# Performance work log

Measured on AMD Instinct MI355X. Metric: run time of the kernel, lower is better.

The kernel has to match this reference:

```python
"""Hybrid autoregressive decoder trunk, 4 layers, pre-RMSNorm, plain residual adds.

Even layers: one combined input projection feeds two parallel mixers whose columns
partition the projection output:
  A: chunked gMLP spatial gating (chunks of 128 positions, causal 128x128 mixing per
     channel group),
  B: MoBA block-sparse attention (key blocks of 256, per-query top-3 fully-past blocks
     chosen by q . mean(k), plus the causal own block; selected blocks gathered).
Odd layers: mixer C, LongNet-style dilated sliding-window attention with
(window, dilation) = (128,1), (512,4), (2048,16); the three outputs per head are merged
with weights proportional to their softmax denominators.
Every branch also gets a SiLU gate path of its own width (Mamba-block style) from the
same input projection; gated branch outputs are concatenated into one output projection.
No positional encoding (NoPE). Final RMSNorm.

Inputs:  x (BATCH, SEQ, D_MODEL) float32 plus parameters (see setup_inputs).
Output:  (BATCH, SEQ, D_MODEL).
"""
import jax, jax.numpy as jnp
from jax import lax

D_MODEL = 1024
BATCH = 16
SEQ = 4096
DEPTH = 4

A_WIDTH = D_MODEL // 2
A_GROUPS = 4
A_GROUP_CH = A_WIDTH // A_GROUPS
A_CHUNK = 128
B_HEAD_DIM = 64
B_HEADS = (D_MODEL // 2) // B_HEAD_DIM
B_WIDTH = B_HEADS * B_HEAD_DIM
MOBA_BLOCK = 256
MOBA_TOPK = 3
MOBA_Q_CHUNK = 8
C_HEAD_DIM = 64
C_HEADS = D_MODEL // C_HEAD_DIM
C_WIDTH = C_HEADS * C_HEAD_DIM
DILATED_CONFIGS = ((128, 1), (512, 4), (2048, 16))
DIL_BLOCK = 128
EVEN_IN = 3 * A_WIDTH + 4 * B_WIDTH
EVEN_MIX = A_WIDTH + B_WIDTH
ODD_IN = 4 * C_WIDTH
N_EVEN = (DEPTH + 1) // 2
N_ODD = DEPTH // 2
NORM_EPS = 1e-6


def rms_norm(x, g):
    xf = x.astype(jnp.float32)
    y = xf * lax.rsqrt(jnp.mean(xf * xf, axis=-1, keepdims=True) + NORM_EPS)
    return (y * g.astype(jnp.float32)).astype(x.dtype)


def layer_norm(x, g, b):
    xf = x.astype(jnp.float32)
    mu = jnp.mean(xf, axis=-1, keepdims=True)
    xc = xf - mu
    y = xc * lax.rsqrt(jnp.mean(xc * xc, axis=-1, keepdims=True) + NORM_EPS)
    return (y * g.astype(jnp.float32) + b.astype(jnp.float32)).astype(x.dtype)


def chunked_gmlp(u, v, ln_g, ln_b, w_s, b_s):
    """u, v: (B,S,A_WIDTH); w_s: (G,T,T); b_s: (G,T). Returns u * (tril(W_s) v + b)."""
    Bn, S, _ = u.shape
    u = jax.nn.gelu(u)
    v = layer_norm(jax.nn.gelu(v), ln_g, ln_b)
    vc = v.reshape(Bn, S // A_CHUNK, A_CHUNK, A_GROUPS, A_GROUP_CH)
    w = jnp.tril(w_s).astype(v.dtype)
    mixed = jnp.einsum('gts,bnsgc->bntgc', w, vc) + b_s.T.astype(v.dtype)[None, None, :, :, None]
    return u * mixed.reshape(Bn, S, A_WIDTH)


def moba_attention(q, k, v):
    """q, k, v: (B,S,H,dh) -> (B,S,H,dh). Causal MoBA with gathered key/value blocks."""
    Bn, S, H, dh = q.shape
    Sp = -(-S // MOBA_BLOCK) * MOBA_BLOCK
    pad = ((0, 0), (0, Sp - S), (0, 0), (0, 0))
    q, k, v = [jnp.pad(t, pad).transpose(0, 2, 1, 3) for t in (q, k, v)]
    nb = Sp // MOBA_BLOCK
    topk = min(MOBA_TOPK, nb)
    scale = dh ** -0.5
    kb = k.reshape(Bn, H, nb, MOBA_BLOCK, dh)
    vb = v.reshape(Bn, H, nb, MOBA_BLOCK, dh)
    k_mean = jnp.mean(kb.astype(jnp.float32), axis=3)
    gate = jnp.einsum('bhsd,bhnd->bhsn', q.astype(jnp.float32), k_mean)
    pos = jnp.arange(Sp)
    past = jnp.arange(nb)[None, :] < (pos // MOBA_BLOCK)[:, None]
    gate = jnp.where(past[None, None], gate, -jnp.inf)
    top_val, top_idx = lax.top_k(gate, topk)
    sel_valid = jnp.isfinite(top_val)
    flat_idx = (jnp.arange(Bn)[:, None, None, None] * H
                + jnp.arange(H)[None, :, None, None]) * nb + top_idx
    kb_flat = kb.reshape(Bn * H * nb, MOBA_BLOCK, dh)
    vb_flat = vb.reshape(Bn * H * nb, MOBA_BLOCK, dh)
    Tq = MOBA_Q_CHUNK
    n_q = Sp // Tq
    q_ch = q.reshape(Bn, H, n_q, Tq, dh).transpose(2, 0, 1, 3, 4)
    idx_ch = flat_idx.reshape(Bn, H, n_q, Tq, topk).transpose(2, 0, 1, 3, 4)
    val_ch = sel_valid.reshape(Bn, H, n_q, Tq, topk).transpose(2, 0, 1, 3, 4)
    n_sel = topk * MOBA_BLOCK

    def step(args):
        qc, ic, vc_, c = args
        blk = (c * Tq) // MOBA_BLOCK
        k_sel = jnp.take(kb_flat, ic, axis=0)
        v_sel = jnp.take(vb_flat, ic, axis=0)
        k_own = lax.dynamic_slice_in_dim(k, blk * MOBA_BLOCK, MOBA_BLOCK, axis=2)
        v_own = lax.dynamic_slice_in_dim(v, blk * MOBA_BLOCK, MOBA_BLOCK, axis=2)
        l_sel = jnp.einsum('bhqd,bhqnkd->bhqnk', qc, k_sel).astype(jnp.float32) * scale
        l_sel = jnp.where(vc_[..., None], l_sel, -jnp.inf).reshape(Bn, H, Tq, n_sel)
        l_own = jnp.einsum('bhqd,bhkd->bhqk', qc, k_own).astype(jnp.float32) * scale
        qpos = c * Tq + jnp.arange(Tq)
        kpos = blk * MOBA_BLOCK + jnp.arange(MOBA_BLOCK)
        l_own = jnp.where((kpos[None, :] <= qpos[:, None])[None, None], l_own, -jnp.inf)
        p = jax.nn.softmax(jnp.concatenate([l_sel, l_own], axis=-1), axis=-1)
        p_sel = p[..., :n_sel].reshape(Bn, H, Tq, topk, MOBA_BLOCK).astype(v.dtype)
        p_own = p[..., n_sel:].astype(v.dtype)
        return (jnp.einsum('bhqnk,bhqnkd->bhqd', p_sel, v_sel)
                + jnp.einsum('bhqk,bhkd->bhqd', p_own, v_own))

    out = lax.map(step, (q_ch, idx_ch, val_ch, jnp.arange(n_q)))
    out = out.transpose(1, 0, 3, 2, 4).reshape(Bn, Sp, H, dh)
    return out[:, :S]


def dilated_window_attention(q, k, v, window, dil):
    """Each query t attends to t, t-d, ..., t-window (keys gathered by stride d).
    Implemented as a banded causal window of window//d steps on each residue-mod-d
    subsequence. Returns normalised output (B,S,H,dh) and log-denominator (B,S,H)."""
    Bn, S, H, dh = q.shape
    n_back = window // dil
    L = DIL_BLOCK
    span = dil * L
    Sp = -(-S // span) * span
    M = Sp // dil
    nb = M // L

    def to_blocks(t):
        t = jnp.pad(t, ((0, 0), (0, Sp - S), (0, 0), (0, 0)))
        return t.reshape(Bn, M, dil, H, dh).transpose(0, 2, 1, 3, 4).reshape(Bn, dil, nb, L, H, dh)

    def with_prev(t):
        prev = jnp.pad(t, ((0, 0), (0, 0), (1, 0), (0, 0), (0, 0), (0, 0)))[:, :, :-1]
        return jnp.concatenate([prev, t], axis=3)

    qb, kb, vb = to_blocks(q), to_blocks(k), to_blocks(v)
    kc, vc = with_prev(kb), with_prev(vb)
    logits = jnp.einsum('brnihd,brnjhd->brnhij', qb, kc).astype(jnp.float32) * (dh ** -0.5)
    i = jnp.arange(L)[:, None]
    j = jnp.arange(2 * L)[None, :]
    rel = L + i - j
    band = (rel >= 0) & (rel <= n_back)
    valid = band[None] & ((jnp.arange(nb)[:, None, None] > 0) | (j >= L)[None])
    logits = jnp.where(valid[None, None, :, None], logits, -jnp.inf)
    m = jnp.max(logits, axis=-1, keepdims=True)
    p = jnp.exp(logits - m)
    den = jnp.sum(p, axis=-1)
    o = jnp.einsum('brnhij,brnjhd->brnihd', p.astype(v.dtype), vc).astype(jnp.float32)
    o = o / den.transpose(0, 1, 2, 4, 3)[..., None]
    lse = (m[..., 0] + jnp.log(den)).transpose(0, 1, 2, 4, 3)
    o = o.reshape(Bn, dil, M, H, dh).transpose(0, 2, 1, 3, 4).reshape(Bn, Sp, H, dh)[:, :S]
    lse = lse.reshape(Bn, dil, M, H).transpose(0, 2, 1, 3).reshape(Bn, Sp, H)[:, :S]
    return o, lse


def dilated_mixture(q, k, v):
    outs, lses = [], []
    for window, dil in DILATED_CONFIGS:
        o, l = dilated_window_attention(q, k, v, window, dil)
        outs.append(o)
        lses.append(l)
    wts = jax.nn.softmax(jnp.stack(lses, axis=0), axis=0)
    y = jnp.einsum('gbsh,gbshd->bshd', wts, jnp.stack(outs, axis=0))
    return y.astype(q.dtype)


def even_layer(hn, w_in, w_out, ln_g, ln_b, w_s, b_s):
    Bn, S, _ = hn.shape
    z = hn @ w_in
    cuts = [A_WIDTH, 2 * A_WIDTH, 3 * A_WIDTH, 3 * A_WIDTH + B_WIDTH,
            3 * A_WIDTH + 2 * B_WIDTH, 3 * A_WIDTH + 3 * B_WIDTH]
    u, v, g_a, q, k, vv, g_b = jnp.split(z, cuts, axis=-1)
    y_a = chunked_gmlp(u, v, ln_g, ln_b, w_s, b_s) * jax.nn.silu(g_a)
    hs = (Bn, S, B_HEADS, B_HEAD_DIM)
    y_b = moba_attention(q.reshape(hs), k.reshape(hs), vv.reshape(hs)).reshape(Bn, S, B_WIDTH)
    y_b = y_b * jax.nn.silu(g_b)
    return jnp.concatenate([y_a, y_b], axis=-1) @ w_out


def odd_layer(hn, w_in, w_out):
    Bn, S, _ = hn.shape
    z = hn @ w_in
    q, k, v, g = jnp.split(z, [C_WIDTH, 2 * C_WIDTH, 3 * C_WIDTH], axis=-1)
    hs = (Bn, S, C_HEADS, C_HEAD_DIM)
    y = dilated_mixture(q.reshape(hs), k.reshape(hs), v.reshape(hs)).reshape(Bn, S, C_WIDTH)
    return (y * jax.nn.silu(g)) @ w_out


def setup_inputs(seed: int = 0) -> dict:
    key = jax.random.key(seed)
    ks = jax.random.split(key, 11)
    f32 = jnp.float32
    nrm = jax.random.normal
    return {
        "x": nrm(ks[0], (BATCH, SEQ, D_MODEL), f32),
        "norm_g": 1.0 + 0.05 * nrm(ks[1], (DEPTH, D_MODEL), f32),
        "final_norm_g": 1.0 + 0.05 * nrm(ks[2], (D_MODEL,), f32),
        "ab_w_in": nrm(ks[3], (N_EVEN, D_MODEL, EVEN_IN), f32) * D_MODEL ** -0.5,
        "ab_w_out": nrm(ks[4], (N_EVEN, EVEN_MIX, D_MODEL), f32) * EVEN_MIX ** -0.5,
        "gmlp_ln_g": 1.0 + 0.05 * nrm(ks[5], (N_EVEN, A_WIDTH), f32),
        "gmlp_ln_b": 0.02 * nrm(ks[6], (N_EVEN, A_WIDTH), f32),
        "gmlp_w_s": nrm(ks[7], (N_EVEN, A_GROUPS, A_CHUNK, A_CHUNK), f32) * A_CHUNK ** -0.5,
        "gmlp_b_s": 1.0 + 0.1 * nrm(ks[8], (N_EVEN, A_GROUPS, A_CHUNK), f32),
        "c_w_in": nrm(ks[9], (N_ODD, D_MODEL, ODD_IN), f32) * D_MODEL ** -0.5,
        "c_w_out": nrm(ks[10], (N_ODD, C_WIDTH, D_MODEL), f32) * C_WIDTH ** -0.5,
    }


def reference(x, norm_g, final_norm_g, ab_w_in, ab_w_out, gmlp_ln_g, gmlp_ln_b,
              gmlp_w_s, gmlp_b_s, c_w_in, c_w_out):
    h = x
    for layer in range(DEPTH):
        idx = layer // 2
        hn = rms_norm(h, norm_g[layer])
        if layer % 2 == 0:
            h = h + even_layer(hn, ab_w_in[idx], ab_w_out[idx], gmlp_ln_g[idx],
                               gmlp_ln_b[idx], gmlp_w_s[idx], gmlp_b_s[idx])
        else:
            h = h + odd_layer(hn, c_w_in[idx], c_w_out[idx])
    return rms_norm(h, final_norm_g)
```

## Files before the change

### kernel.hip

```cpp
#include <hip/hip_runtime.h>
#include <hip/hip_cooperative_groups.h>
#include <cstdio>
#include <cstdint>
#include <cmath>
namespace cg = cooperative_groups;
namespace pg8 {
#define PG8_LAS __attribute__((address_space(3)))
typedef unsigned short bf16_t;
typedef short bf16x8 __attribute__((ext_vector_type(8)));
typedef float f32x4 __attribute__((ext_vector_type(4)));
typedef unsigned u32x4 __attribute__((ext_vector_type(4)));
constexpr int BM = 256, BK = 64, HALF = 128, HTB = HALF * BK * 2  , STAGE_BYTES = 8 * HTB, NXCD = 8, WGM = 8;

__host__ __device__ __forceinline__ int lds_byte(int r, int c) { const int st = (r >> 4) * 2 + (c >> 5), rr = r & 15, cc = c & 31, ob = rr * 64 + cc * 2; return st * 1024 + (ob ^ (((ob >> 9) & 1) << 5)); }
__host__ __device__ __forceinline__ void stage_rc(int b, int& R, int& C) { const int st = b / 1024, sb = b % 1024, swz = sb ^ (((sb >> 9) & 1) << 5); R = (st >> 1) * 16 + swz / 64; C = (st & 1) * 32 + (swz % 64) / 2; }
__host__ __device__ __forceinline__ int perm32(int rho) { const int n = rho >> 4, i = rho & 15; return 8 * (i >> 2) + 4 * n + (i & 3); }

struct Unit { int pm, pn; };
struct Gemm { const bf16_t* A; const bf16_t* Bt; int M, N, K; };

struct StaticOrder {
    int nM, nN, nwg, G, c;
    __host__ __device__ void init(int M, int N, int G_, int c_) { nM = M / BM; nN = N / BM; nwg = nM * nN; G = G_; c = c_; }
    __host__ __device__ bool next(int i, Unit& u) const {
// ... 1061 lines not shown
    for (int r = 1; r < 16; ++r) { mta = fmaxf(mta, sa[r]); mtb = fmaxf(mtb, sb[r]); }
    mta = fmaxf(mta, __shfl_xor(mta, 32)); mtb = fmaxf(mtb, __shfl_xor(mtb, 32));
    if (__any(mta > a.m + RESCALE_THR || mtb > b.m + RESCALE_THR)) {
        const float mna_ = fmaxf(a.m, mta), mnb_ = fmaxf(b.m, mtb);
        const float fa = __builtin_amdgcn_exp2f(a.m - mna_), fb = __builtin_amdgcn_exp2f(b.m - mnb_);
        a.l *= fa; a.m = mna_; b.l *= fb; b.m = mnb_;
#pragma unroll
        for (int r = 0; r < 16; ++r) { a.o0[r] *= fa; a.o1[r] *= fa; b.o0[r] *= fb; b.o1[r] *= fb; }
    }
    const float mna = a.m, mnb = b.m;
    const f32x2_t ma2 = {mna, mna}, mb2 = {mnb, mnb}; f32x2_t acca = {0.f, 0.f}, accb = {0.f, 0.f};
#pragma unroll
    for (int r = 0; r < 16; r += 2) {
        f32x2_t va = (f32x2_t){sa[r], sa[r + 1]} - ma2, vb = (f32x2_t){sb[r], sb[r + 1]} - mb2;
        va.x = __builtin_amdgcn_exp2f(va.x); va.y = __builtin_amdgcn_exp2f(va.y); vb.x = __builtin_amdgcn_exp2f(vb.x); vb.y = __builtin_amdgcn_exp2f(vb.y);
        acca += va; accb += vb;
        sa[r] = va.x; sa[r + 1] = va.y; sb[r] = vb.x; sb[r + 1] = vb.y;
    }
    a.l += acca.x + acca.y; b.l += accb.x + accb.y;
    v4u pa0, pa1, pb0, pb1;
    pa0.x = cvtpk_s(sa[0], sa[1]); pa0.y = cvtpk_s(sa[2], sa[3]); pa0.z = cvtpk_s(sa[4], sa[5]); pa0.w = cvtpk_s(sa[6], sa[7]);
    pa1.x = cvtpk_s(sa[8], sa[9]); pa1.y = cvtpk_s(sa[10], sa[11]); pa1.z = cvtpk_s(sa[12], sa[13]); pa1.w = cvtpk_s(sa[14], sa[15]);
    pb0.x = cvtpk_s(sb[0], sb[1]); pb0.y = cvtpk_s(sb[2], sb[3]); pb0.z = cvtpk_s(sb[4], sb[5]); pb0.w = cvtpk_s(sb[6], sb[7]);
    pb1.x = cvtpk_s(sb[8], sb[9]); pb1.y = cvtpk_s(sb[10], sb[11]); pb1.z = cvtpk_s(sb[12], sb[13]); pb1.w = cvtpk_s(sb[14], sb[15]);
    const bf16x8 fa0 = __builtin_bit_cast(bf16x8, pa0), fa1 = __builtin_bit_cast(bf16x8, pa1), fb0 = __builtin_bit_cast(bf16x8, pb0), fb1 = __builtin_bit_cast(bf16x8, pb1);
    __builtin_amdgcn_sched_barrier(0); mid(); __builtin_amdgcn_sched_barrier(0);
    const int to = (4 * hi + qq) * 64 + (16 * (grp & 1) + 4 * pp) * 2;
#define VFRAG2(base, ks, d0) ({ const s16x4 lo_ = vtr((base) + to + ((2 * (ks)) * 2 + (d0)) * 512), hi_ = vtr((base) + to + ((2 * (ks) + 1) * 2 + (d0)) * 512); (bf16x8){lo_[0], lo_[1], lo_[2], lo_[3], hi_[0], hi_[1], hi_[2], hi_[3]}; })
    a.o0 = __builtin_amdgcn_mfma_f32_32x32x16_bf16(VFRAG2(vla, 0, 0), fa0, a.o0, 0, 0, 0);
    b.o0 = __builtin_amdgcn_mfma_f32_32x32x16_bf16(VFRAG2(vlb, 0, 0), fb0, b.o0, 0, 0, 0);
    a.o1 = __builtin_amdgcn_mfma_f32_32x32x16_bf16(VFRAG2(vla, 0, 1), fa0, a.o1, 0, 0, 0);
    b.o1 = __builtin_amdgcn_mfma_f32_32x32x16_bf16(VFRAG2(vlb, 0, 1), fb0, b.o1, 0, 0, 0);
    a.o0 = __builtin_amdgcn_mfma_f32_32x32x16_bf16(VFRAG2(vla, 1, 0), fa1, a.o0, 0, 0, 0);
    b.o0 = __builtin_amdgcn_mfma_f32_32x32x16_bf16(VFRAG2(vlb, 1, 0), fb1, b.o0, 0, 0, 0);
    a.o1 = __builtin_amdgcn_mfma_f32_32x32x16_bf16(VFRAG2(vla, 1, 1), fa1, a.o1, 0, 0, 0);
    b.o1 = __builtin_amdgcn_mfma_f32_32x32x16_bf16(VFRAG2(vlb, 1, 1), fb1, b.o1, 0, 0, 0);
#undef VFRAG2
}
template <int MODE>
__device__ __forceinline__ void attn_compute2(AttnSt& a, AttnSt& b, const bf16x8 (&qa)[4], const bf16x8 (&qb)[4], const TileRegs& RA, const TileRegs& RB, LAS unsigned char* wl, int lane, int dd0, int kmina, int kminb) {
    attn_stage2(RA, RB, wl, lane); attn_compute2_lds<MODE>(a, b, qa, qb, wl, lane, dd0, kmina, kminb, [] {});
}

__device__ __forceinline__ void phase_dilated_2(const Args& A, LAS unsigned char* lds, int gwv, int NGW, int wave, int lane) {
    const bf16* Z = (const bf16*)(A.ws + WS_Z); bf16* Y = (bf16*)(A.ws + WS_Y);
    LAS unsigned char* wl = lds + wave * 16384;
    const int r32 = lane & 31, hi = lane >> 5;
    for (int U = gwv; U < 16384; U += NGW) {
        const int rd = U >> 10, g2 = U & 1023, X = g2 >> 7, lp = g2 & 127;
        const int bh = 32 * X + 2 * rd + (lp >> 6), pi = lp & 63, c = pi >> 3, r16a = 2 * (pi & 7);
        const int b = bh >> 4, hh = bh & 15;
        const size_t rowbase = (size_t)b * SEQ;
        const int tqa = 512 * c + r16a + 16 * r32;
        const bf16* zqa = Z + (rowbase + tqa) * ODD_IN; const bf16* zqb = zqa + ODD_IN;
        bf16x8 qa[4], qb[4];
#pragma unroll
        for (int d0 = 0; d0 < 4; ++d0) { qa[d0] = *(const bf16x8*)(zqa + hh * 64 + 16 * d0 + 8 * hi); qb[d0] = *(const bf16x8*)(zqb + hh * 64 + 16 * d0 + 8 * hi); }
        AttnSt sa, sb; sa.o0 = f32x16{}; sa.o1 = f32x16{}; sa.m = -1e30f; sa.l = 0.f; sb.o0 = f32x16{}; sb.o1 = f32x16{}; sb.m = -1e30f; sb.l = 0.f;
        const bf16* Vh = Z + rowbase * ODD_IN + 2048 + hh * 64 + 8 * (lane & 7);
#pragma unroll 1
        for (int cfg = 0; cfg < 3; ++cfg) {
            const int dil = (cfg == 0) ? 16 : (cfg == 1) ? 4 : 1, sstep = 16 / dil, ntile = (cfg == 0) ? 5 : (cfg == 1) ? 8 : 20;
            const int rdla = r16a & (dil - 1), rdlb = (r16a + 1) & (dil - 1);
            const int mba = (512 * c + r16a - rdla) / dil - 128, mbb = (512 * c + r16a + 1 - rdlb) / dil - 128;
            const int tau0 = mbb < 0 ? (-mbb) / 32 : 0;
            const size_t vst = (size_t)dil * ODD_IN;
#pragma unroll 1
            for (int tau = tau0; tau < ntile; ++tau) {
                TileRegs RA, RB;
                { const int mv = mba + 32 * tau + (lane >> 3); const int m0_ = mv < 0 ? 0 : mv, m1_ = mv + 8 < 0 ? 0 : mv + 8, m2_ = mv + 16 < 0 ? 0 : mv + 16, m3_ = mv + 24 < 0 ? 0 : mv + 24;
                  const bf16* vb = Vh + (size_t)rdla * ODD_IN; attn_load(RA, 1024, vb + m0_ * vst, vb + m1_ * vst, vb + m2_ * vst, vb + m3_ * vst); }
                { const int mv = mbb + 32 * tau + (lane >> 3); const int m0_ = mv < 0 ? 0 : mv, m1_ = mv + 8 < 0 ? 0 : mv + 8, m2_ = mv + 16 < 0 ? 0 : mv + 16, m3_ = mv + 24 < 0 ? 0 : mv + 24;
                  const bf16* vb = Vh + (size_t)rdlb * ODD_IN; attn_load(RB, 1024, vb + m0_ * vst, vb + m1_ * vst, vb + m2_ * vst, vb + m3_ * vst); }
                attn_compute2<3>(sa, sb, qa, qb, RA, RB, wl, lane, 128 + sstep * r32 - 32 * tau, -(mba + 32 * tau), -(mbb + 32 * tau));
            }
        }
        attn_store(sa, zqa + 3072 + hh * 64, Y + (rowbase + tqa) * D + hh * 64, lane);
        attn_store(sb, zqb + 3072 + hh * 64, Y + (rowbase + tqa + 1) * D + hh * 64, lane);
    }
}


__device__ __forceinline__ void attn_state_store(const AttnSt& st, bf16* orow, float* lsep, int lane) {
    const int hi = lane >> 5;
    const float lt = st.l + __shfl_xor(st.l, 32), inv = 1.0f / lt;
#pragma unroll
    for (int d0 = 0; d0 < 2; ++d0)
#pragma unroll
        for (int pr = 0; pr < 2; ++pr) {
            v2u w2[2];
#pragma unroll
            for (int k = 0; k < 2; ++k) { const int rq = 2 * pr + k; const f32x16& o = d0 ? st.o1 : st.o0; w2[k].x = cvtpk_s(o[4 * rq + 0] * inv, o[4 * rq + 1] * inv); w2[k].y = cvtpk_s(o[4 * rq + 2] * inv, o[4 * rq + 3] * inv); }
            *(v4u*)(orow + 32 * d0 + 16 * pr + 8 * hi) = pair_to_wide(w2[0], w2[1]);
        }
    if (hi == 0) *lsep = st.m + __builtin_amdgcn_logf(lt);
}
__device__ __forceinline__ void attn_state_load(AttnSt& st, const bf16* orow, const float* lsep, int lane) {
    const int hi = lane >> 5;
#pragma unroll
    for (int d0 = 0; d0 < 2; ++d0)
#pragma unroll
        for (int pr = 0; pr < 2; ++pr) {
            const v4u w = *(const v4u*)(orow + 32 * d0 + 16 * pr + 8 * hi); v2u g2[2]; wide_to_pair(w, g2[0], g2[1]);
            f32x16& o = d0 ? st.o1 : st.o0;
#pragma unroll
            for (int k = 0; k < 2; ++k) { const int rq = 2 * pr + k; o[4 * rq + 0] = bf_lo(g2[k].x); o[4 * rq + 1] = bf_hi(g2[k].x); o[4 * rq + 2] = bf_lo(g2[k].y); o[4 * rq + 3] = bf_hi(g2[k].y); }
        }
    st.m = *lsep; st.l = hi ? 0.f : 1.f;
}
__device__ __forceinline__ void attn_state_store_lds(const AttnSt& st, LAS unsigned char* ex, int p, int lane) {
    const int hi = lane >> 5, sw = (p & 7) ^ ((p >> 4) & 7);
    const float lt = st.l + __shfl_xor(st.l, 32), inv = 1.0f / lt;
#pragma unroll
    for (int d0 = 0; d0 < 2; ++d0)
#pragma unroll
        for (int pr = 0; pr < 2; ++pr) {
            v2u w2[2];
#pragma unroll
            for (int k = 0; k < 2; ++k) { const int rq = 2 * pr + k; const f32x16& o = d0 ? st.o1 : st.o0; w2[k].x = cvtpk_s(o[4 * rq + 0] * inv, o[4 * rq + 1] * inv); w2[k].y = cvtpk_s(o[4 * rq + 2] * inv, o[4 * rq + 3] * inv); }
            *(LAS v4u*)(ex + p * 128 + (((4 * d0 + 2 * pr + hi) ^ sw) << 4)) = pair_to_wide(w2[0], w2[1]);
        }
    if (hi == 0) *(LAS float*)(ex + 65536 + 4 * p) = st.m + __builtin_amdgcn_logf(lt);
}
__device__ __forceinline__ void attn_state_load_lds(AttnSt& st, const LAS unsigned char* ex, int p, int lane) {
    const int hi = lane >> 5, sw = (p & 7) ^ ((p >> 4) & 7);
#pragma unroll
    for (int d0 = 0; d0 < 2; ++d0)
#pragma unroll
        for (int pr = 0; pr < 2; ++pr) {
            const v4u w = *(const LAS v4u*)(ex + p * 128 + (((4 * d0 + 2 * pr + hi) ^ sw) << 4)); v2u g2[2]; wide_to_pair(w, g2[0], g2[1]);
            f32x16& o = d0 ? st.o1 : st.o0;
#pragma unroll
            for (int k = 0; k < 2; ++k) { const int rq = 2 * pr + k; o[4 * rq + 0] = bf_lo(g2[k].x); o[4 * rq + 1] = bf_hi(g2[k].x); o[4 * rq + 2] = bf_lo(g2[k].y); o[4 * rq + 3] = bf_hi(g2[k].y); }
        }
    st.m = *(const LAS float*)(ex + 65536 + 4 * p); st.l = hi ? 0.f : 1.f;
}

__device__ __forceinline__ void phase_dilated_3(const Args& A, LAS unsigned char* lds, int G, int vcu, int wave, int lane) {
    const bf16* Z = (const bf16*)(A.ws + WS_Z); bf16* Y = (bf16*)(A.ws + WS_Y);
    bf16* EX = (bf16*)A.out; float* LSE = A.out + (size_t)32 * 1024 * 1024;
    LAS unsigned char* wl = lds + wave * 16384;
    const int r32 = lane & 31, hi = lane >> 5;
    for (int U = vcu; U < 2048; U += G) {
        const int c = U >> 8, bh = U & 255, b = bh >> 4, hh = bh & 15, T0 = 512 * c;
        const size_t rowbase = (size_t)b * SEQ;
        const bf16* Vh = Z + rowbase * ODD_IN + 2048 + hh * 64 + 8 * (lane & 7);
        {
            const int r16a = 2 * wave, pa = r16a + 16 * r32;
            bf16x8 qa[4], qb[4];
            { const bf16* zqa = Z + (rowbase + T0 + pa) * ODD_IN + hh * 64 + 8 * hi;
#pragma unroll
              for (int d0 = 0; d0 < 4; ++d0) { qa[d0] = *(const bf16x8*)(zqa + 16 * d0); qb[d0] = *(const bf16x8*)(zqa + ODD_IN + 16 * d0); } }
            AttnSt sa, sb; sa.o0 = f32x16{}; sa.o1 = f32x16{}; sa.m = -1e30f; sa.l = 0.f; sb.o0 = f32x16{}; sb.o1 = f32x16{}; sb.m = -1e30f; sb.l = 0.f;
#define P1_PARAMS(ti) const int dil_ = (ti) < 5 ? 16 : 4, tau_ = (ti) < 5 ? (ti) : (ti) - 5; const int rdla_ = r16a & (dil_ - 1), rdlb_ = (r16a + 1) & (dil_ - 1); const int mba_ = (T0 + r16a - rdla_) / dil_ - 128 + 32 * tau_
#define P1_ADDR(ti) P1_PARAMS(ti); const size_t vst_ = (size_t)dil_ * ODD_IN; const int mv = mba_ + (lane >> 3); const int m0_ = mv < 0 ? 0 : mv, m1_ = mv + 8 < 0 ? 0 : mv + 8, m2_ = mv + 16 < 0 ? 0 : mv + 16, m3_ = mv + 24 < 0 ? 0 : mv + 24; \
                const bf16* va_ = Vh + (size_t)rdla_ * ODD_IN; const bf16* vb_ = Vh + (size_t)rdlb_ * ODD_IN
#define P1_LOADK(ti) do { P1_ADDR(ti); attn_load_k(RA, 1024, va_ + m0_ * vst_, va_ + m1_ * vst_, va_ + m2_ * vst_, va_ + m3_ * vst_); attn_load_k(RB, 1024, vb_ + m0_ * vst_, vb_ + m1_ * vst_, vb_ + m2_ * vst_, vb_ + m3_ * vst_); } while (0)
#define P1_LOADV(ti) do { P1_ADDR(ti); attn_load_v(RA, va_ + m0_ * vst_, va_ + m1_ * vst_, va_ + m2_ * vst_, va_ + m3_ * vst_); attn_load_v(RB, vb_ + m0_ * vst_, vb_ + m1_ * vst_, vb_ + m2_ * vst_, vb_ + m3_ * vst_); } while (0)
#pragma unroll 1
            for (int ti = 0; ti < 13; ++ti) {
                { P1_PARAMS(ti); if (mba_ + 31 < 0) continue; }
                TileRegs RA, RB;
                P1_LOADK(ti);
                P1_PARAMS(ti);
                attn_compute2_kv<3>(sa, sb, qa, qb, RA, RB, wl, lane, 128 + (16 / dil_) * r32 - 32 * tau_, -mba_, -mba_, [&] { P1_LOADV(ti); }, [] {});
            }
#undef P1_ADDR
#undef P1_LOADK
#undef P1_LOADV
#undef P1_PARAMS
            __syncthreads();
            attn_state_store_lds(sa, lds, pa, lane);
            attn_state_store_lds(sb, lds, pa + 1, lane);
        }
        {
            const int pa = 64 * wave + r32, pb = pa + 32;
            bf16x8 qa[4], qb[4];
            { const bf16* zqa = Z + (rowbase + T0 + pa) * ODD_IN + hh * 64 + 8 * hi;
#pragma unroll
              for (int d0 = 0; d0 < 4; ++d0) { qa[d0] = *(const bf16x8*)(zqa + 16 * d0); qb[d0] = *(const bf16x8*)(zqa + (size_t)32 * ODD_IN + 16 * d0); } }
            __syncthreads();
            AttnSt sa, sb;
            attn_state_load_lds(sa, lds, pa, lane);
            attn_state_load_lds(sb, lds, pb, lane);
            __syncthreads();
            v2u gga[2][4], ggb[2][4];
            { const bf16* zg = Z + (rowbase + T0 + pa) * ODD_IN + 3072 + hh * 64; attn_gate_load(gga, zg, lane); attn_gate_load(ggb, zg + (size_t)32 * ODD_IN, lane); }
            const int mba = T0 + 64 * wave - 128, mbb = mba + 32;
            const size_t vst = (size_t)ODD_IN;
#define P2_ADDR(tau) const int mva = mba + 32 * (tau) + (lane >> 3), mvb = mva + 32; \
                const int a0_ = mva < 0 ? 0 : mva, a1_ = mva + 8 < 0 ? 0 : mva + 8, a2_ = mva + 16 < 0 ? 0 : mva + 16, a3_ = mva + 24 < 0 ? 0 : mva + 24; \
                const int b0_ = mvb < 0 ? 0 : mvb, b1_ = mvb + 8 < 0 ? 0 : mvb + 8, b2_ = mvb + 16 < 0 ? 0 : mvb + 16, b3_ = mvb + 24 < 0 ? 0 : mvb + 24
#define P2_LOADK(tau) do { P2_ADDR(tau); attn_load_k(RA, 1024, Vh + a0_ * vst, Vh + a1_ * vst, Vh + a2_ * vst, Vh + a3_ * vst); attn_load_k(RB, 1024, Vh + b0_ * vst, Vh + b1_ * vst, Vh + b2_ * vst, Vh + b3_ * vst); } while (0)
#define P2_LOADV(tau) do { P2_ADDR(tau); attn_load_v(RA, Vh + a0_ * vst, Vh + a1_ * vst, Vh + a2_ * vst, Vh + a3_ * vst); attn_load_v(RB, Vh + b0_ * vst, Vh + b1_ * vst, Vh + b2_ * vst, Vh + b3_ * vst); } while (0)
#pragma unroll 1
            for (int tau = 0; tau < 5; ++tau) {
                if (mbb + 32 * tau + 31 < 0) continue;
                TileRegs RA, RB;
                P2_LOADK(tau);
                attn_compute2_kv<3>(sa, sb, qa, qb, RA, RB, wl, lane, 128 + r32 - 32 * tau, -(mba + 32 * tau), -(mbb + 32 * tau), [&] { P2_LOADV(tau); }, [] {});
            }
#undef P2_ADDR
#undef P2_LOADK
#undef P2_LOADV
            { int pa2 = pa; asm volatile("" : "+v"(pa2));
              bf16* yr = Y + (rowbase + T0 + pa2) * D + hh * 64;
              attn_store_g(sa, gga, yr, lane); attn_store_g(sb, ggb, yr + (size_t)32 * D, lane); }
        }
    }
}

__device__ __forceinline__ void phase_dilated(const Args& A, LAS unsigned char* lds, int gwv, int NGW, int wave, int lane) {
    const bf16* Z = (const bf16*)(A.ws + WS_Z); bf16* Y = (bf16*)(A.ws + WS_Y);
    LAS unsigned char* vl = lds + wave * 4096;
    const int r32 = lane & 31, hi = lane >> 5;
    for (int U = gwv; U < 32768; U += NGW) {
        const int rd = U >> 11, g2 = U & 2047, X = g2 >> 8, lwv = g2 & 255;
        const int bh = 32 * X + 2 * rd + (lwv >> 7), gi = lwv & 127, c = gi >> 4, r16 = gi & 15;
        const int b = bh >> 4, hh = bh & 15;
        const size_t rowbase = (size_t)b * SEQ;
        const int tq = 512 * c + r16 + 16 * r32;
        const bf16* zq = Z + (rowbase + tq) * ODD_IN;
        bf16x8 qf[4];
#pragma unroll
        for (int d0 = 0; d0 < 4; ++d0) qf[d0] = *(const bf16x8*)(zq + hh * 64 + 16 * d0 + 8 * hi);
        AttnSt st; st.o0 = f32x16{}; st.o1 = f32x16{}; st.m = -1e30f; st.l = 0.f;
        const bf16* Kh = Z + rowbase * ODD_IN + 1024 + hh * 64; const bf16* Vh = Z + rowbase * ODD_IN + 2048 + hh * 64;
#pragma unroll 1
        for (int cfg = 0; cfg < 3; ++cfg) {
            const int dil = (cfg == 0) ? 16 : (cfg == 1) ? 4 : 1, sstep = 16 / dil, ntile = (cfg == 0) ? 5 : (cfg == 1) ? 8 : 20;
            const int rdl = r16 & (dil - 1), mbase = (512 * c + r16 - rdl) / dil - 128;
            for (int tau = 0; tau < ntile; ++tau) {
                const int m0 = mbase + 32 * tau;
                if (m0 + 31 < 0) continue;
                const int mk = m0 + r32, mkc = mk < 0 ? 0 : mk;
                const bf16* kp = Kh + (size_t)(rdl + dil * mkc) * ODD_IN + 8 * hi;
                const int mv = m0 + (lane >> 3);
                const int mv0 = mv < 0 ? 0 : mv, mv1 = mv + 8 < 0 ? 0 : mv + 8, mv2 = mv + 16 < 0 ? 0 : mv + 16, mv3 = mv + 24 < 0 ? 0 : mv + 24;
                const bf16* vb = Vh + (size_t)rdl * ODD_IN + 8 * (lane & 7); const size_t vst = (size_t)dil * ODD_IN;
                const int dd0 = 128 + sstep * r32 - 32 * tau;
                attn_tile(st, qf, kp, vb + mv0 * vst, vb + mv1 * vst, vb + mv2 * vst, vb + mv3 * vst, vl, lane, true,
                          [&](int kk) { const int dd = dd0 - kk; return dd >= 0 && dd <= 128 && (m0 + kk) >= 0; });
            }
        }
        attn_store(st, zq + 3072 + hh * 64, Y + (rowbase + tq) * D + hh * 64, lane);
    }
}
#define XB_TMO      128
#define XB_XCNT(j)  (256  + 64 * (j))
#define XB_XSUB(j)  (1280 + 64 * (j))
#define XB_XGEN(j)  (2304 + 64 * (j))
#define XB_TOP      3328
#define XB_TOPGEN   3392
#define XCD_BAR_WORDS 3456
#define XB_SPIN_CAP (1u << 18)

__device__ __forceinline__ unsigned xb_ld(unsigned* p)              { return __hip_atomic_load(p, __ATOMIC_RELAXED, __HIP_MEMORY_SCOPE_AGENT); }
__device__ __forceinline__ unsigned xb_add(unsigned* p, unsigned v) { return __hip_atomic_fetch_add(p, v, __ATOMIC_RELAXED, __HIP_MEMORY_SCOPE_AGENT); }
__device__ __forceinline__ unsigned xb_xcc_id() { return (unsigned)__builtin_amdgcn_s_getreg((3 << 11) | 20) & 0xFu; }
#define XB_SPIN(cond, bar) do { unsigned _sp = 0; while (cond) { __builtin_amdgcn_s_sleep(1); \
    if ((++_sp & 255u) == 0u) { if (xb_ld(&(bar)[XB_TMO])) break; if (_sp > XB_SPIN_CAP) { atomicAdd(&(bar)[XB_TMO], 1u); break; } } } } while (0)

struct XcdBarrier {
    unsigned* bar; unsigned x;
    volatile LAS unsigned* st;
};

__device__ __forceinline__ XcdBarrier xcd_barrier_post(unsigned* bar, volatile LAS unsigned* st) {
    XcdBarrier b; b.bar = bar; b.x = xb_xcc_id(); b.st = st;
    if (threadIdx.x == 0) (void)xb_add(&bar[XB_XCNT(b.x)], 1u);
    return b;
}
__device__ __forceinline__ void xcd_barrier_complete(unsigned* bar, unsigned x, unsigned& nloc, unsigned& nx) {
    const unsigned G = gridDim.x * gridDim.y * gridDim.z;
    unsigned sum, cnt, mine, sp = 0u;
    for (;;) {
        sum = 0u; cnt = 0u; mine = 0u;
#pragma unroll
        for (unsigned j = 0; j < 16; ++j) { const unsigned c = xb_ld(&bar[XB_XCNT(j)]); sum += c; cnt += (c > 0u) ? 1u : 0u; mine = (j == x) ? c : mine; }
        if (sum == G) break;
        __builtin_amdgcn_s_sleep(1);
        if ((++sp & 255u) == 0u) { if (xb_ld(&bar[XB_TMO])) break; if (sp > XB_SPIN_CAP) { atomicAdd(&bar[XB_TMO], 1u); break; } }
    }
    nloc = mine > 0u ? mine : 1u; nx = cnt > 0u ? cnt : 1u;
}

__device__ __forceinline__ void xcd_barrier(const XcdBarrier& b) {
    asm volatile("s_waitcnt vmcnt(0)" ::: "memory");
    __syncthreads();
    if (threadIdx.x == 0) {
        unsigned* bar = b.bar;
        __builtin_amdgcn_s_waitcnt(0);
        unsigned nloc = b.st[0], nx = b.st[1];
        if (nloc == 0u) { xcd_barrier_complete(bar, b.x, nloc, nx); b.st[0] = nloc; b.st[1] = nx; }
        const unsigned old = xb_add(&bar[XB_XSUB(b.x)], 1u);
        const unsigned gen = old / nloc;
        if (old + 1u == (gen + 1u) * nloc) {
            __builtin_amdgcn_fence(__ATOMIC_RELEASE, "agent");
            asm volatile("s_waitcnt vmcnt(0)" ::: "memory");
            const unsigned og = xb_add(&bar[XB_TOP], 1u);
            const unsigned tg = og / nx;
            if (og + 1u == (tg + 1u) * nx) xb_add(&bar[XB_TOPGEN], 1u);
            else XB_SPIN(xb_ld(&bar[XB_TOPGEN]) == tg, bar);
            __builtin_amdgcn_fence(__ATOMIC_ACQUIRE, "agent");
            xb_add(&bar[XB_XGEN(b.x)], 1u);
            asm volatile("s_waitcnt vmcnt(0)" ::: "memory");
        } else {
            XB_SPIN(xb_ld(&bar[XB_XGEN(b.x)]) == gen, bar);
            __builtin_amdgcn_fence(__ATOMIC_ACQUIRE, "agent");
            asm volatile("s_waitcnt vmcnt(0)" ::: "memory");
        }
    }
    __syncthreads();
}
__device__ __forceinline__ void phase_final(const Args& A, int gwv, int NGW, int lane) {
    const float* ssqp = (const float*)(A.ws + WS_SSQ);
    f32x4 fg[4];
#pragma unroll
    for (int j = 0; j < 4; ++j) fg[j] = *((const f32x4*)A.final_g + lane + 64 * j);
    for (int m = gwv; m < M; m += 2 * NGW) {
        const int m2 = m + NGW;
        const f32x4* sp = (const f32x4*)(ssqp + (size_t)m * 16); const f32x4* sp2 = (const f32x4*)(ssqp + (size_t)m2 * 16);
        f32x4* hr = (f32x4*)(A.out + (size_t)m * D) + lane; f32x4* hr2 = (f32x4*)(A.out + (size_t)m2 * D) + lane;
        const f32x4 a = sp[0], b = sp[1], c = sp[2], d = sp[3], a2 = sp2[0], b2 = sp2[1], c2 = sp2[2], d2 = sp2[3];
        f32x4 v[4], w[4];
#pragma unroll
        for (int j = 0; j < 4; ++j) { v[j] = hr[64 * j]; w[j] = hr2[64 * j]; }
        const float ss = (((a[0] + a[1]) + (a[2] + a[3])) + ((b[0] + b[1]) + (b[2] + b[3]))) + (((c[0] + c[1]) + (c[2] + c[3])) + ((d[0] + d[1]) + (d[2] + d[3])));
        const float ss2 = (((a2[0] + a2[1]) + (a2[2] + a2[3])) + ((b2[0] + b2[1]) + (b2[2] + b2[3]))) + (((c2[0] + c2[1]) + (c2[2] + c2[3])) + ((d2[0] + d2[1]) + (d2[2] + d2[3])));
        const float rstd = __builtin_amdgcn_rsqf(ss * (1.0f / 1024.0f) + NORM_EPS), rstd2 = __builtin_amdgcn_rsqf(ss2 * (1.0f / 1024.0f) + NORM_EPS);
#pragma unroll
        for (int j = 0; j < 4; ++j) { hr[64 * j] = v[j] * rstd * fg[j]; hr2[64 * j] = w[j] * rstd2 * fg[j]; }
    }
}

#define CAS __attribute__((address_space(4)))
#define FRESH_IDS() int lane = lane_k, wave = wave_k, vcu = vcu_k; asm volatile("" : "+v"(lane), "+s"(wave), "+s"(vcu)); const int gwv = vcu * NWAVES + wave; (void)gwv;
#define GRID_SYNC() do { asm volatile("s_waitcnt vmcnt(0) lgkmcnt(0)" ::: "memory"); __syncthreads(); \
    if (wave_k == 0) { __builtin_amdgcn_fence(__ATOMIC_RELEASE, "agent"); asm volatile("s_waitcnt vmcnt(0)" ::: "memory"); } \
    grid.sync(); \
    if (wave_k == 0) { __builtin_amdgcn_fence(__ATOMIC_ACQUIRE, "agent"); asm volatile("s_waitcnt vmcnt(0)" ::: "memory"); } \
    __syncthreads(); } while (0)
#ifdef NO_XBAR
#define XBAR_SYNC() GRID_SYNC()
#else
#define XBAR_SYNC() xcd_barrier(xbar)
#endif
#define FRESH_ARGS() ({ const CAS Args* ap_ = (const CAS Args*)__builtin_amdgcn_kernarg_segment_ptr(); asm volatile("" : "+s"(ap_)); Args a_; a_ = *(const Args*)ap_; a_; })
__global__ void __launch_bounds__(NTHREADS, 2) mega_fwd(Args Akern) {
    extern __shared__ __attribute__((aligned(16))) unsigned char lds_raw[];
    cg::grid_group grid = cg::this_grid();
    LAS unsigned char* lds = (LAS unsigned char*)lds_raw;
    const int tid = threadIdx.x, lane_k = tid & 63, wave_k = __builtin_amdgcn_readfirstlane(tid >> 6);
    const int G = gridDim.x, bx = blockIdx.x;
    const int vcu_k = (G % 8 == 0) ? (bx % 8) * (G / 8) + bx / 8 : bx;
    const int NGW = G * NWAVES;
    if (tid < 2) ((volatile LAS unsigned*)(lds + 131072))[tid] = 0u;
    __syncthreads();
    const XcdBarrier xbar = xcd_barrier_post((unsigned*)(Akern.ws + WS_CTL), (volatile LAS unsigned*)(lds + 131072));
// ... 121 lines not shown
```

Baseline: 5.259 ms.

## Split dilation-4 pass into its own row-mapped stage in dilated attention

The first pass of the fused dilated-attention phase now handles only the dilation-16 tiles. The dilation-4 tiles move to a new middle stage that reassigns query rows to waves (groups of 4 consecutive rows) so each wave's key window is contiguous and less is clamped. The accumulated attention state passes between the stages through LDS, which adds barriers. Gate loads move to just before the final store to lower register pressure during the window loop.

```diff
diff --git a/kernel.hip b/kernel.hip
--- a/kernel.hip
+++ b/kernel.hip
@@ -1237,13 +1237,13 @@
 #pragma unroll
               for (int d0 = 0; d0 < 4; ++d0) { qa[d0] = *(const bf16x8*)(zqa + 16 * d0); qb[d0] = *(const bf16x8*)(zqa + ODD_IN + 16 * d0); } }
             AttnSt sa, sb; sa.o0 = f32x16{}; sa.o1 = f32x16{}; sa.m = -1e30f; sa.l = 0.f; sb.o0 = f32x16{}; sb.o1 = f32x16{}; sb.m = -1e30f; sb.l = 0.f;
-#define P1_PARAMS(ti) const int dil_ = (ti) < 5 ? 16 : 4, tau_ = (ti) < 5 ? (ti) : (ti) - 5; const int rdla_ = r16a & (dil_ - 1), rdlb_ = (r16a + 1) & (dil_ - 1); const int mba_ = (T0 + r16a - rdla_) / dil_ - 128 + 32 * tau_
+#define P1_PARAMS(ti) const int dil_ = 16, tau_ = (ti); const int rdla_ = r16a & (dil_ - 1), rdlb_ = (r16a + 1) & (dil_ - 1); const int mba_ = (T0 + r16a - rdla_) / dil_ - 128 + 32 * tau_
 #define P1_ADDR(ti) P1_PARAMS(ti); const size_t vst_ = (size_t)dil_ * ODD_IN; const int mv = mba_ + (lane >> 3); const int m0_ = mv < 0 ? 0 : mv, m1_ = mv + 8 < 0 ? 0 : mv + 8, m2_ = mv + 16 < 0 ? 0 : mv + 16, m3_ = mv + 24 < 0 ? 0 : mv + 24; \
                 const bf16* va_ = Vh + (size_t)rdla_ * ODD_IN; const bf16* vb_ = Vh + (size_t)rdlb_ * ODD_IN
 #define P1_LOADK(ti) do { P1_ADDR(ti); attn_load_k(RA, 1024, va_ + m0_ * vst_, va_ + m1_ * vst_, va_ + m2_ * vst_, va_ + m3_ * vst_); attn_load_k(RB, 1024, vb_ + m0_ * vst_, vb_ + m1_ * vst_, vb_ + m2_ * vst_, vb_ + m3_ * vst_); } while (0)
 #define P1_LOADV(ti) do { P1_ADDR(ti); attn_load_v(RA, va_ + m0_ * vst_, va_ + m1_ * vst_, va_ + m2_ * vst_, va_ + m3_ * vst_); attn_load_v(RB, vb_ + m0_ * vst_, vb_ + m1_ * vst_, vb_ + m2_ * vst_, vb_ + m3_ * vst_); } while (0)
 #pragma unroll 1
-            for (int ti = 0; ti < 13; ++ti) {
+            for (int ti = 0; ti < 5; ++ti) {
                 { P1_PARAMS(ti); if (mba_ + 31 < 0) continue; }
                 TileRegs RA, RB;
                 P1_LOADK(ti);
@@ -1259,6 +1259,34 @@
             attn_state_store_lds(sb, lds, pa + 1, lane);
         }
         {
+            const int g4 = wave >> 1, r4a = 2 * (wave & 1), p4 = r4a + 128 * g4 + 4 * r32;
+            __syncthreads();
+            AttnSt sa, sb;
+            attn_state_load_lds(sa, lds, p4, lane);
+            attn_state_load_lds(sb, lds, p4 + 1, lane);
+            bf16x8 qa[4], qb[4];
+            { const bf16* zqa = Z + (rowbase + T0 + p4) * ODD_IN + hh * 64 + 8 * hi;
+#pragma unroll
+              for (int d0 = 0; d0 < 4; ++d0) { qa[d0] = *(const bf16x8*)(zqa + 16 * d0); qb[d0] = *(const bf16x8*)(zqa + ODD_IN + 16 * d0); } }
+            __syncthreads();
+            const int mb = T0 / 4 + 32 * g4 - 128;
+            const size_t vst = (size_t)4 * ODD_IN;
+#pragma unroll 1
+            for (int tau = 0; tau < 5; ++tau) {
+                const int m0 = mb + 32 * tau;
+                if (m0 + 31 < 0) continue;
+                const int mv = m0 + (lane >> 3); const int m0_ = mv < 0 ? 0 : mv, m1_ = mv + 8 < 0 ? 0 : mv + 8, m2_ = mv + 16 < 0 ? 0 : mv + 16, m3_ = mv + 24 < 0 ? 0 : mv + 24;
+                const bf16* va_ = Vh + (size_t)r4a * ODD_IN; const bf16* vb_ = va_ + ODD_IN;
+                TileRegs RA, RB;
+                attn_load_k(RA, 1024, va_ + m0_ * vst, va_ + m1_ * vst, va_ + m2_ * vst, va_ + m3_ * vst); attn_load_k(RB, 1024, vb_ + m0_ * vst, vb_ + m1_ * vst, vb_ + m2_ * vst, vb_ + m3_ * vst);
+                attn_compute2_kv<3>(sa, sb, qa, qb, RA, RB, wl, lane, 128 + r32 - 32 * tau, -m0, -m0,
+                                    [&] { attn_load_v(RA, va_ + m0_ * vst, va_ + m1_ * vst, va_ + m2_ * vst, va_ + m3_ * vst); attn_load_v(RB, vb_ + m0_ * vst, vb_ + m1_ * vst, vb_ + m2_ * vst, vb_ + m3_ * vst); }, [] {});
+            }
+            __syncthreads();
+            attn_state_store_lds(sa, lds, p4, lane);
+            attn_state_store_lds(sb, lds, p4 + 1, lane);
+        }
+        {
             const int pa = 64 * wave + r32, pb = pa + 32;
             bf16x8 qa[4], qb[4];
             { const bf16* zqa = Z + (rowbase + T0 + pa) * ODD_IN + hh * 64 + 8 * hi;
@@ -1269,8 +1297,6 @@
             attn_state_load_lds(sa, lds, pa, lane);
             attn_state_load_lds(sb, lds, pb, lane);
             __syncthreads();
-            v2u gga[2][4], ggb[2][4];
-            { const bf16* zg = Z + (rowbase + T0 + pa) * ODD_IN + 3072 + hh * 64; attn_gate_load(gga, zg, lane); attn_gate_load(ggb, zg + (size_t)32 * ODD_IN, lane); }
             const int mba = T0 + 64 * wave - 128, mbb = mba + 32;
             const size_t vst = (size_t)ODD_IN;
 #define P2_ADDR(tau) const int mva = mba + 32 * (tau) + (lane >> 3), mvb = mva + 32; \
@@ -1289,7 +1315,8 @@
 #undef P2_LOADK
 #undef P2_LOADV
             { int pa2 = pa; asm volatile("" : "+v"(pa2));
-              bf16* yr = Y + (rowbase + T0 + pa2) * D + hh * 64;
+              bf16* yr = Y + (rowbase + T0 + pa2) * D + hh * 64; const bf16* zg = Z + (rowbase + T0 + pa2) * ODD_IN + 3072 + hh * 64;
+              v2u gga[2][4], ggb[2][4]; attn_gate_load(gga, zg, lane); attn_gate_load(ggb, zg + (size_t)32 * ODD_IN, lane);
               attn_store_g(sa, gga, yr, lane); attn_store_g(sb, ggb, yr + (size_t)32 * D, lane); }
         }
     }
```

Measured after the change: 5.211 ms. About the same (-0.9%).
